# Kernel tuning notes

Hardware: AMD Instinct MI355X
Metric: run time of the kernel (lower is better)

The kernel has to match this reference:

```python
import jax
import jax.numpy as jnp
from jax import lax
import numpy as np

D_MODEL = 1024
BATCH = 16
SEQ = 256
DEPTH = 1
DEC_BATCH = 4
DEC_SEQ = 2048

GRID_W = 64
CHUNK = 64
RET_HEADS = 4
RET_DK = 128
RET_DV = 256
DN_HEADS = 4
DN_DK = 128
DN_DV = 256
CONV_WIDTH = 3
ROPE_BASE = 10000.0
EPS = 1e-6
D_FF = (((8 * D_MODEL + 2) // 3) + 255) // 256 * 256
RET_QK = RET_HEADS * RET_DK
RET_VW = RET_HEADS * RET_DV
DN_QK = DN_HEADS * DN_DK
DN_VW = DN_HEADS * DN_DV
DN_CONV_CH = 2 * DN_QK + DN_VW
IN_WIDTHS = (RET_QK, RET_QK, RET_VW, RET_VW, DN_QK, DN_QK, DN_VW, DN_VW, 2 * DN_HEADS, 2 * DN_HEADS, D_MODEL, D_MODEL)
IN_COLS = 2 * RET_QK + 2 * RET_VW + 2 * DN_QK + 2 * DN_VW + 4 * DN_HEADS + 2 * D_MODEL


def _split_cols(t, widths):
    idx, acc = [], 0
    for w in widths[:-1]:
        acc += w
        idx.append(acc)
    return jnp.split(t, idx, axis=-1)


def _rmsnorm(x, w):
    xf = x.astype(jnp.float32)
    y = xf * lax.rsqrt(jnp.mean(xf * xf, axis=-1, keepdims=True) + EPS)
    return (y * w.astype(jnp.float32)).astype(x.dtype)


def _l2norm(x):
    xf = x.astype(jnp.float32)
    return xf * lax.rsqrt(jnp.sum(xf * xf, axis=-1, keepdims=True) + EPS)


def _flip(t):
    return t[:, ::-1]


def _to_chunks(t):
    B, L = t.shape[:2]
    t = t.reshape((B, L // CHUNK, CHUNK) + t.shape[2:])
    perm = (1, 0, 3, 2) + tuple(range(4, t.ndim))
    return jnp.transpose(t, perm)


def _from_chunks(t):
    n, B, H, C, d = t.shape
    return jnp.transpose(t, (1, 0, 3, 2, 4)).reshape(B, n * C, H, d)


def _grid_rope(L):
    rows = L // GRID_W
    row_idx = jnp.repeat(jnp.arange(rows, dtype=jnp.float32), GRID_W)
    col_idx = (jnp.arange(L) % GRID_W).astype(jnp.float32)
    n_freq = RET_DK // 4
    freqs = ROPE_BASE ** (-jnp.arange(n_freq, dtype=jnp.float32) / n_freq)
    ang = jnp.concatenate([row_idx[:, None] * freqs, col_idx[:, None] * freqs], axis=-1)
    return jnp.cos(ang), jnp.sin(ang)


def _apply_rope(x, cos, sin):
    xp = x.astype(jnp.float32).reshape(x.shape[:-1] + (x.shape[-1] // 2, 2))
    x0, x1 = xp[..., 0], xp[..., 1]
    c, s = cos[None, :, None, :], sin[None, :, None, :]
    out = jnp.stack([x0 * c - x1 * s, x0 * s + x1 * c], axis=-1)
    return out.reshape(x.shape).astype(x.dtype)


def _short_conv(x, w):
    C = x.shape[-1]
    pad = CONV_WIDTH // 2
    return lax.conv_general_dilated(x, w[:, None, :].astype(x.dtype), window_strides=(1,), padding=[(pad, pad)], dimension_numbers=('NWC', 'WIO', 'NWC'), feature_group_count=C)


def _retention_chunked(q, k, v, log_gamma, s0):
    qc, kc, vc = (_to_chunks(t.astype(jnp.float32)) for t in (q, k, v))
    pos = jnp.arange(CHUNK, dtype=jnp.float32)
    diff = pos[:, None] - pos[None, :]
    lower = diff >= 0
    lg = log_gamma.astype(jnp.float32)[:, None, None]
    intra = jnp.where(lower, jnp.exp(lg * jnp.where(lower, diff, 0.0)), 0.0)
    q_dec = jnp.exp(lg[:, :, 0] * (pos + 1.0))
    k_dec = jnp.exp(lg[:, :, 0] * (CHUNK - 1.0 - pos))
    c_dec = jnp.exp(lg[:, 0, 0] * CHUNK)

    def step(S, inp):
        qi, ki, vi = inp
        scores = jnp.einsum('bhid,bhjd->bhij', qi, ki) * intra
        o = jnp.einsum('bhij,bhjv->bhiv', scores, vi) + jnp.einsum('bhid,bhdv->bhiv', qi, S) * q_dec[..., None]
        S = S * c_dec[:, None, None] + jnp.einsum('bhjd,bhjv->bhdv', ki * k_dec[..., None], vi)
        return S, o

    S, oc = lax.scan(step, s0.astype(jnp.float32), (qc, kc, vc))
    return _from_chunks(oc), S


def _gated_delta_chunked(q, k, v, beta, log_alpha, s0):
    qc, kc, vc = (_to_chunks(t.astype(jnp.float32)) for t in (q, k, v))
    bc, ac = _to_chunks(beta.astype(jnp.float32)), _to_chunks(log_alpha.astype(jnp.float32))
    tril = jnp.tril(jnp.ones((CHUNK, CHUNK), dtype=bool))
    strict = jnp.tril(jnp.ones((CHUNK, CHUNK), dtype=bool), -1)
    eye = jnp.eye(CHUNK, dtype=jnp.float32)

    def step(S, inp):
        qi, ki, vi, bi, ai = inp
        g = jnp.cumsum(ai, axis=-1)
        decay = jnp.exp(jnp.where(tril, g[..., :, None] - g[..., None, :], -jnp.inf))
        kb = ki * bi[..., None]
        a_mat = eye + jnp.where(strict, jnp.einsum('bhid,bhjd->bhij', kb, ki) * decay, 0.0)
        u = lax.linalg.triangular_solve(a_mat, vi * bi[..., None], left_side=True, lower=True, unit_diagonal=True)
        w = lax.linalg.triangular_solve(a_mat, kb * jnp.exp(g)[..., None], left_side=True, lower=True, unit_diagonal=True)
        v_new = u - jnp.einsum('bhcd,bhdv->bhcv', w, S)
        scores = jnp.einsum('bhid,bhjd->bhij', qi, ki) * decay
        o = jnp.einsum('bhcd,bhdv->bhcv', qi * jnp.exp(g)[..., None], S) + jnp.einsum('bhij,bhjv->bhiv', scores, v_new)
        g_last = g[..., -1:]
        S = S * jnp.exp(g_last)[..., None] + jnp.einsum('bhcd,bhcv->bhdv', ki * jnp.exp(g_last - g)[..., None], v_new)
        return S, o

    S, oc = lax.scan(step, s0.astype(jnp.float32), (qc, kc, vc, bc, ac))
    return _from_chunks(oc), S


def _token_mixers(h, p, s_ret0, s_dn0, rope):
    B, L, _ = h.shape
    proj = h @ p['w_in']
    r_q, r_k, r_v, r_g, d_q, d_k, d_v, d_z, d_b, d_a, g_r, g_d = _split_cols(proj, IN_WIDTHS)

    rq = r_q.reshape(B, L, RET_HEADS, RET_DK) * (RET_DK ** -0.5)
    rk = r_k.reshape(B, L, RET_HEADS, RET_DK)
    rv = r_v.reshape(B, L, RET_HEADS, RET_DV)
    if rope is not None:
        rq = _apply_rope(rq, rope[0], rope[1])
        rk = _apply_rope(rk, rope[0], rope[1])
    log_gamma = jax.nn.log_sigmoid(p['ret_decay_logit'].astype(jnp.float32))
    o_f, sr_f = _retention_chunked(rq, rk, rv, log_gamma[0], s_ret0[:, 0])
    o_b, sr_b = _retention_chunked(_flip(rq), _flip(rk), _flip(rv), log_gamma[1], s_ret0[:, 1])
    o_r = o_f + _flip(o_b)
    mu = jnp.mean(o_r, axis=-1, keepdims=True)
    var = jnp.mean(jnp.square(o_r - mu), axis=-1, keepdims=True)
    o_r = (o_r - mu) * lax.rsqrt(var + EPS) * p['ret_gn_w'].astype(jnp.float32).reshape(RET_HEADS, RET_DV)
    y_r = (jax.nn.silu(r_g) * o_r.reshape(B, L, RET_VW).astype(h.dtype)) @ p['w_ret_o']

    qkv = jax.nn.silu(_short_conv(jnp.concatenate([d_q, d_k, d_v], axis=-1), p['conv_w']))
    dq, dk, dv = _split_cols(qkv, (DN_QK, DN_QK, DN_VW))
    dq = _l2norm(dq.reshape(B, L, DN_HEADS, DN_DK)) * (DN_DK ** -0.5)
    dk = _l2norm(dk.reshape(B, L, DN_HEADS, DN_DK))
    dv = dv.reshape(B, L, DN_HEADS, DN_DV)
    beta = jax.nn.sigmoid(d_b.astype(jnp.float32)).reshape(B, L, 2, DN_HEADS)
    log_alpha = -jnp.exp(p['dn_a_log'].astype(jnp.float32)) * jax.nn.softplus(d_a.astype(jnp.float32).reshape(B, L, 2, DN_HEADS) + p['dn_dt_bias'].astype(jnp.float32))
    od_f, sd_f = _gated_delta_chunked(dq, dk, dv, beta[:, :, 0], log_alpha[:, :, 0], s_dn0[:, 0])
    od_b, sd_b = _gated_delta_chunked(_flip(dq), _flip(dk), _flip(dv), _flip(beta[:, :, 1]), _flip(log_alpha[:, :, 1]), s_dn0[:, 1])
    o_d = od_f + _flip(od_b)
    o_d = o_d * lax.rsqrt(jnp.mean(o_d * o_d, axis=-1, keepdims=True) + EPS) * p['dn_norm_w'].astype(jnp.float32)
    o_d = o_d * jax.nn.silu(d_z.astype(jnp.float32).reshape(B, L, DN_HEADS, DN_DV))
    y_d = o_d.reshape(B, L, DN_VW).astype(h.dtype) @ p['w_dn_o']

    merged = jax.nn.sigmoid(g_r) * y_r + jax.nn.sigmoid(g_d) * y_d
    out = merged @ p['w_out']
    return out, jnp.stack([sr_f, sr_b], axis=1), jnp.stack([sd_f, sd_b], axis=1)


def _layer(x, cond, s_ret0, s_dn0, rope, p):
    mod = (jax.nn.silu(cond) @ p['w_mod'] + p['b_mod'])[:, None, :]
    sh1, sc1, g1, sh2, sc2, g2 = jnp.split(mod, 6, axis=-1)
    nw = p['norm_w']
    h = _rmsnorm(x, nw[0]) * (1 + sc1) + sh1
    m, s_ret, s_dn = _token_mixers(h, p, s_ret0, s_dn0, rope)
    x = x + g1 * _rmsnorm(m, nw[1])
    h = _rmsnorm(x, nw[2]) * (1 + sc2) + sh2
    gate, up = jnp.split(h @ p['w_ffn_in'], 2, axis=-1)
    f = (jax.nn.silu(gate) * up) @ p['w_ffn_out']
    x = x + g2 * _rmsnorm(f, nw[3])
    return x, s_ret, s_dn


def setup_inputs(seed: int = 0) -> dict:
    key = jax.random.key(seed)
    ks = jax.random.split(key, 24)
    f32 = jnp.float32

    def nrm(k, shape, scale):
        return jax.random.normal(k, shape, f32) * scale

    heads_exp = 5.0 + jnp.arange(RET_HEADS, dtype=f32)
    ret_logit0 = jnp.log(jnp.exp2(heads_exp) - 1.0)
    dt = jnp.exp(jax.random.uniform(ks[12], (DEPTH, 2, DN_HEADS), f32, np.log(1e-3), np.log(1e-1)))
    return {
        'x_prompt': nrm(ks[0], (BATCH, SEQ, D_MODEL), 1.0),
        'x_sample': nrm(ks[1], (DEC_BATCH, DEC_SEQ, D_MODEL), 1.0),
        'c': nrm(ks[2], (DEC_BATCH, D_MODEL), 1.0),
        'state_ret': nrm(ks[3], (DEC_BATCH, DEPTH, 2, RET_HEADS, RET_DK, RET_DV), 0.1),
        'state_dn': nrm(ks[4], (DEC_BATCH, DEPTH, 2, DN_HEADS, DN_DK, DN_DV), 0.1),
        'c_ctx': nrm(ks[5], (D_MODEL,), 1.0),
        'w_mod': nrm(ks[6], (DEPTH, D_MODEL, 6 * D_MODEL), 0.5 * D_MODEL ** -0.5),
        'b_mod': nrm(ks[7], (DEPTH, 6 * D_MODEL), 0.02),
        'norm_w': 1.0 + nrm(ks[8], (DEPTH, 4, D_MODEL), 0.02),
        'w_in': nrm(ks[9], (DEPTH, D_MODEL, IN_COLS), D_MODEL ** -0.5),
        'conv_w': nrm(ks[10], (DEPTH, CONV_WIDTH, DN_CONV_CH), CONV_WIDTH ** -0.5),
        'ret_decay_logit': ret_logit0 + nrm(ks[11], (DEPTH, 2, RET_HEADS), 0.1),
        'ret_gn_w': 1.0 + nrm(ks[13], (DEPTH, RET_VW), 0.02),
        'dn_a_log': jnp.log(jax.random.uniform(ks[14], (DEPTH, 2, DN_HEADS), f32, 1.0, 16.0)),
        'dn_dt_bias': dt + jnp.log(-jnp.expm1(-dt)),
        'dn_norm_w': 1.0 + nrm(ks[15], (DEPTH, DN_DV), 0.02),
        'w_ret_o': nrm(ks[16], (DEPTH, RET_VW, D_MODEL), RET_VW ** -0.5),
        'w_dn_o': nrm(ks[17], (DEPTH, DN_VW, D_MODEL), DN_VW ** -0.5),
        'w_out': nrm(ks[18], (DEPTH, D_MODEL, D_MODEL), D_MODEL ** -0.5),
        'w_ffn_in': nrm(ks[19], (DEPTH, D_MODEL, 2 * D_FF), D_MODEL ** -0.5),
        'w_ffn_out': nrm(ks[20], (DEPTH, D_FF, D_MODEL), D_FF ** -0.5),
    }


def reference(x_prompt, x_sample, c, state_ret, state_dn, c_ctx, w_mod, b_mod, norm_w, w_in, conv_w, ret_decay_logit, ret_gn_w, dn_a_log, dn_dt_bias, dn_norm_w, w_ret_o, w_dn_o, w_out, w_ffn_in, w_ffn_out):
    rope = _grid_rope(x_sample.shape[1])
    ctx_cond = c_ctx[None, :]
    n_ctx = x_prompt.shape[0]
    zero_ret = jnp.zeros((n_ctx, 2, RET_HEADS, RET_DK, RET_DV), jnp.float32)
# ... rest of the reference not shown
```

## Files before the change

### kernel.hip

```cpp
#include <hip/hip_runtime.h>
#include <hip/hip_cooperative_groups.h>
#include <cstdio>
#include <cstdint>
namespace cg = cooperative_groups;

#define LAS __attribute__((address_space(3)))
typedef unsigned short bf16_t;
typedef short bf16x8 __attribute__((ext_vector_type(8)));
typedef float f32x4 __attribute__((ext_vector_type(4)));
typedef float f32x2 __attribute__((ext_vector_type(2)));
typedef unsigned u32x4 __attribute__((ext_vector_type(4)));
typedef unsigned u32x2 __attribute__((ext_vector_type(2)));

constexpr int D = 1024, MCTX = 4096, MLAT = 8192, MTOT = 12288, LCTX = 256, LLAT = 2048, NCTX = 16, NLAT = 4;
constexpr int NH = 4, DK = 128, DV = 256, DFF = 2816, INC = 8208;
constexpr float EPS = 1e-6f;
constexpr float QSCALE = 0.08838834764831845f;
constexpr int NTHREADS = 512, NWAVES = 8;
constexpr int LDS_BYTES = 135168;
constexpr int Q_RQ = 0, Q_RK = 512, Q_RV = 1024, Q_DQ = 2048, Q_DK = 2560, Q_DV = 3072, LDQ = 4096;
constexpr int G_RG = 0, G_DZ = 1024, G_GR = 2048, G_GD = 3072, LDG = 4096;
constexpr int C_RQ = 0, C_RG = 2048, C_DQ = 3072, C_DZ = 5120, C_DB = 6144, C_GR = 6160;

constexpr size_t MiB = 1u << 20;
constexpr size_t WS_MOD = 0;
constexpr size_t WS_ROPE = 128 * 1024;
constexpr size_t WS_BAR = 1152 * 1024;
constexpr size_t WS_BA = 1280 * 1024;
constexpr size_t WS_WQKV = 2 * MiB;
constexpr size_t WS_WGATE = 10 * MiB;
constexpr size_t WS_WRO = 18 * MiB, WS_WDO = 20 * MiB, WS_WOUT = 22 * MiB;
constexpr size_t WS_H = 24 * MiB;
constexpr size_t WS_QKV = 48 * MiB;
constexpr size_t WS_MATS_DN = 144 * MiB;
constexpr size_t WS_MATS_RT = 170 * MiB;
constexpr size_t WS_KB = 182 * MiB;
constexpr size_t WS_HALO = 194 * MiB;
constexpr size_t WS_O = 196 * MiB;
constexpr size_t WS_END = 244 * MiB;
constexpr size_t WS_AR = 144 * MiB, WS_AD = 168 * MiB, WS_MERGED = 144 * MiB;
constexpr size_t WS_WF1 = 144 * MiB, WS_WF2 = 155 * MiB;

struct Params {
  const float* in[21];
  float* out;
  unsigned char* ws;
};
enum { I_XP = 0, I_XS, I_C, I_SRET, I_SDN, I_CCTX, I_WMOD, I_BMOD, I_NORMW, I_WIN, I_CONVW, I_DECAY, I_GNW, I_ALOG, I_DTB, I_DNW, I_WRO, I_WDO, I_WOUT, I_WF1, I_WF2 };

__device__ __forceinline__ float bf2f(unsigned short b) { return __uint_as_float((unsigned)b << 16); }
__device__ __forceinline__ unsigned f2bf(float f) { unsigned u = __float_as_uint(f); return (u + 0x7fffu + ((u >> 16) & 1u)) >> 16; }
typedef __bf16 bfx2_t __attribute__((ext_vector_type(2)));
__device__ __forceinline__ unsigned pk2(float lo, float hi) { const f32x2 t = {lo, hi}; return __builtin_bit_cast(unsigned, __builtin_convertvector(t, bfx2_t)); }
__device__ __forceinline__ unsigned cvt_pk_bf16(float lo, float hi) { return pk2(lo, hi); }

__device__ __forceinline__ float lo_bf(unsigned w) { return __uint_as_float(w << 16); }
__device__ __forceinline__ float hi_bf(unsigned w) { return __uint_as_float(w & 0xffff0000u); }
__device__ __forceinline__ float siluf(float x) { return x * __builtin_amdgcn_rcpf(1.f + __expf(-x)); }
__device__ __forceinline__ float sigmf(float x) { return __builtin_amdgcn_rcpf(1.f + __expf(-x)); }
__device__ __forceinline__ float softplusf(float x) { return x > 20.f ? x : log1pf(expf(x)); }
__device__ __forceinline__ float wave_sum(float v) {
#pragma unroll
  for (int o = 1; o < 64; o <<= 1) v += __shfl_xor(v, o);
  return v;
}
__device__ __forceinline__ int lane_id() { return (int)__builtin_amdgcn_mbcnt_hi(~0u, __builtin_amdgcn_mbcnt_lo(~0u, 0u)); }
__device__ __forceinline__ int cond_of_row(int m) { return m < MCTX ? 0 : 1 + (m - MCTX) / LLAT; }
__device__ __forceinline__ const float* xrow(const Params& p, int m) { return m < MCTX ? p.in[I_XP] + (size_t)m * D : p.in[I_XS] + (size_t)(m - MCTX) * D; }


__device__ __forceinline__ int lane_id();
#define XB_TMO      128
#define XB_XCNT(j)  (256  + 64 * (j))
#define XB_XSUB(j)  (1280 + 64 * (j))
#define XB_XGEN(j)  (2304 + 64 * (j))
#define XB_TOP      3328
#define XB_TOPGEN   3392
#define XCD_BAR_WORDS 3456
#define XB_SPIN_CAP (1u << 18)
__device__ __forceinline__ unsigned xb_ld(unsigned* p)              { return __hip_atomic_load(p, __ATOMIC_RELAXED, __HIP_MEMORY_SCOPE_AGENT); }
__device__ __forceinline__ unsigned xb_add(unsigned* p, unsigned v) { return __hip_atomic_fetch_add(p, v, __ATOMIC_RELAXED, __HIP_MEMORY_SCOPE_AGENT); }
__device__ __forceinline__ unsigned xb_xcc_id() { return (unsigned)__builtin_amdgcn_s_getreg((3 << 11) | 20) & 0xFu; }
#define XB_SPIN(cond, bar) do { unsigned _sp = 0; while (cond) { __builtin_amdgcn_s_sleep(1); \
    if ((++_sp & 255u) == 0u) { if (xb_ld(&(bar)[XB_TMO])) break; if (_sp > XB_SPIN_CAP) { atomicAdd(&(bar)[XB_TMO], 1u); break; } } } } while (0)
struct XcdBarrier { unsigned* bar; unsigned x; volatile LAS unsigned* st; };
__device__ __forceinline__ XcdBarrier xcd_barrier_post(unsigned* bar, volatile LAS unsigned* st) {
  XcdBarrier b; b.bar = bar; b.x = xb_xcc_id(); b.st = st;
  if (threadIdx.x == 0) (void)xb_add(&bar[XB_XCNT(b.x)], 1u);
  return b;
}
__device__ __forceinline__ void xcd_barrier_complete(unsigned* bar, unsigned x, unsigned& nloc, unsigned& nx) {
  const unsigned G = gridDim.x * gridDim.y * gridDim.z;
  unsigned sum, cnt, mine, sp = 0u;
  for (;;) {
    sum = 0u; cnt = 0u; mine = 0u;
#pragma unroll
    for (unsigned j = 0; j < 16; ++j) { const unsigned c = xb_ld(&bar[XB_XCNT(j)]); sum += c; cnt += (c > 0u) ? 1u : 0u; mine = (j == x) ? c : mine; }
    if (sum == G) break;
    __builtin_amdgcn_s_sleep(1);
    if ((++sp & 255u) == 0u) { if (xb_ld(&bar[XB_TMO])) break; if (sp > XB_SPIN_CAP) { atomicAdd(&bar[XB_TMO], 1u); break; } }
  }
  nloc = mine > 0u ? mine : 1u; nx = cnt > 0u ? cnt : 1u;
}
__device__ __forceinline__ void xcd_barrier(const XcdBarrier& b, const int wave) {
  asm volatile("s_waitcnt vmcnt(0)" ::: "memory");
  __syncthreads();
  if (wave == 0 && lane_id() == 0) {
    unsigned* bar = b.bar;
    __builtin_amdgcn_s_waitcnt(0);
    unsigned nloc = b.st[0], nx = b.st[1];
    if (nloc == 0u) { xcd_barrier_complete(bar, b.x, nloc, nx); b.st[0] = nloc; b.st[1] = nx; }
    const unsigned old = xb_add(&bar[XB_XSUB(b.x)], 1u);
    const unsigned gen = old / nloc;
    if (old + 1u == (gen + 1u) * nloc) {
      __builtin_amdgcn_fence(__ATOMIC_RELEASE, "agent");
      asm volatile("s_waitcnt vmcnt(0)" ::: "memory");
      const unsigned og = xb_add(&bar[XB_TOP], 1u);
      const unsigned tg = og / nx;
      if (og + 1u == (tg + 1u) * nx) xb_add(&bar[XB_TOPGEN], 1u);
      else XB_SPIN(xb_ld(&bar[XB_TOPGEN]) == tg, bar);
      __builtin_amdgcn_fence(__ATOMIC_ACQUIRE, "agent");
      xb_add(&bar[XB_XGEN(b.x)], 1u);
      asm volatile("s_waitcnt vmcnt(0)" ::: "memory");
    } else {
      XB_SPIN(xb_ld(&bar[XB_XGEN(b.x)]) == gen, bar);
      __builtin_amdgcn_fence(__ATOMIC_ACQUIRE, "agent");
      asm volatile("s_waitcnt vmcnt(0)" ::: "memory");
    }
  }
  __syncthreads();
}

namespace pg8 {
constexpr int BM = 256, BK = 64, HALF = 128, HTB = HALF * BK * 2, STAGE_BYTES = 8 * HTB, NXCD = 8, WGM = 8;
__host__ __device__ __forceinline__ int lds_byte(int r, int c) { const int st = (r >> 4) * 2 + (c >> 5), rr = r & 15, cc = c & 31, ob = rr * 64 + cc * 2; return st * 1024 + (ob ^ (((ob >> 9) & 1) << 5)); }
__host__ __device__ __forceinline__ void stage_rc(int b, int& R, int& C) { const int st = b / 1024, sb = b % 1024, swz = sb ^ (((sb >> 9) & 1) << 5); R = (st >> 1) * 16 + swz / 64; C = (st & 1) * 32 + (swz % 64) / 2; }
__host__ __device__ __forceinline__ int perm32(int rho) { const int n = rho >> 4, i = rho & 15; return 8 * (i >> 2) + 4 * n + (i & 3); }
struct Unit { int pm, pn; };
struct Gemm { const bf16_t* A; const bf16_t* Bt; int M, N, K; };
struct StaticOrder {
  int nM, nN, nwg, G, c;
  __host__ __device__ void init(int M, int N, int G_, int c_) { nM = M / BM; nN = N / BM; nwg = nM * nN; G = G_; c = c_; }
  __host__ __device__ bool next(int i, Unit& u) const {
    const long L = (long)i * G + c; if (L >= nwg) return false;
    int wgid = (int)L; { const int q = nwg / NXCD, r = nwg % NXCD, xcd = wgid % NXCD, off = wgid / NXCD; wgid = (xcd < r ? xcd * (q + 1) : r * (q + 1) + (xcd - r) * q) + off; }
    const int nig = WGM * nN, gid = wgid / nig, fm = gid * WGM, gsz = (nM - fm) < WGM ? (nM - fm) : WGM;
    u.pm = fm + ((wgid % nig) % gsz); u.pn = (wgid % nig) / gsz; return true;
  }
  __device__ __forceinline__ void a_ready(const Unit&) const {}
  __device__ __forceinline__ void done(const Unit&) const {}
};

template <int MODE  > struct EpiBf16Act {
  static constexpr bool PERM = true, AFTER_DRAIN = false;
  bf16_t* O; int ldc;
  __device__ __forceinline__ void operator()(const f32x4 (&acc)[2][2][4][2], const Unit& u, int wr, int wc, int fr, int fq) const {
    const int row0 = u.pm * BM + wr * 64 + fr, col0 = u.pn * BM + wc * 32 + 8 * fq;
    const bool sg = u.pn >= 8;
#pragma unroll
    for (int ai = 0; ai < 2; ++ai)
#pragma unroll
      for (int m = 0; m < 4; ++m) { bf16_t* rowp = O + (size_t)(row0 + ai * HALF + m * 16) * ldc + col0;
#pragma unroll
        for (int bj = 0; bj < 2; ++bj) { f32x4 v0 = acc[ai][bj][m][0], v1 = acc[ai][bj][m][1];
          if (MODE == 1) {
#pragma unroll
            for (int i = 0; i < 4; ++i) { const float s0 = __builtin_amdgcn_rcpf(1.f + __expf(-v0[i])), s1 = __builtin_amdgcn_rcpf(1.f + __expf(-v1[i]));
              v0[i] = sg ? s0 : v0[i] * s0; v1[i] = sg ? s1 : v1[i] * s1; } }
          u32x4 w; w.x = cvt_pk_bf16(v0[0], v0[1]); w.y = cvt_pk_bf16(v0[2], v0[3]); w.z = cvt_pk_bf16(v1[0], v1[1]); w.w = cvt_pk_bf16(v1[2], v1[3]);
          *(u32x4*)(rowp + bj * HALF) = w; } }
  }
};
struct EpiQKV {
  static constexpr bool PERM = true, AFTER_DRAIN = false;
  bf16_t* O; int ldc; bf16_t* HALO;
  __device__ __forceinline__ void operator()(const f32x4 (&acc)[2][2][4][2], const Unit& u, int wr, int wc, int fr, int fq) const {
    const int row0 = u.pm * BM + wr * 64 + fr, col0 = u.pn * BM + wc * 32 + 8 * fq;
#pragma unroll
    for (int ai = 0; ai < 2; ++ai)
#pragma unroll
      for (int m = 0; m < 4; ++m) { const int row = row0 + ai * HALF + m * 16; bf16_t* rowp = O + (size_t)row * ldc + col0;
#pragma unroll
        for (int bj = 0; bj < 2; ++bj) { const f32x4 v0 = acc[ai][bj][m][0], v1 = acc[ai][bj][m][1];
          u32x4 w; w.x = cvt_pk_bf16(v0[0], v0[1]); w.y = cvt_pk_bf16(v0[2], v0[3]); w.z = cvt_pk_bf16(v1[0], v1[1]); w.w = cvt_pk_bf16(v1[2], v1[3]);
          *(u32x4*)(rowp + bj * HALF) = w;
          if (u.pn >= 8 && ((m == 0 && fr == 0) || (m == 3 && fr == 15)))
            *(u32x4*)(HALO + ((size_t)(row >> 6) * 2 + (m == 3 ? 1 : 0)) * 2048 + (col0 - 2048) + bj * HALF) = w; } }
  }
};
struct EpiGateMul {
  static constexpr bool PERM = true, AFTER_DRAIN = false;
  bf16_t* O; int ldc; const bf16_t* G; int ldg; const bf16_t* Add;
  __device__ __forceinline__ void operator()(const f32x4 (&acc)[2][2][4][2], const Unit& u, int wr, int wc, int fr, int fq) const {
    const int row0 = u.pm * BM + wr * 64 + fr, col0 = u.pn * BM + wc * 32 + 8 * fq;
#pragma unroll
    for (int ai = 0; ai < 2; ++ai)
#pragma unroll
      for (int m = 0; m < 4; ++m) { const size_t r = (size_t)(row0 + ai * HALF + m * 16);
#pragma unroll
        for (int bj = 0; bj < 2; ++bj) { const f32x4 v0 = acc[ai][bj][m][0], v1 = acc[ai][bj][m][1];
          const u32x4 g = *(const u32x4*)(G + r * ldg + col0 + bj * HALF);
          float o[8] = {v0[0] * lo_bf(g.x), v0[1] * hi_bf(g.x), v0[2] * lo_bf(g.y), v0[3] * hi_bf(g.y), v1[0] * lo_bf(g.z), v1[1] * hi_bf(g.z), v1[2] * lo_bf(g.w), v1[3] * hi_bf(g.w)};
          if (Add) { const u32x4 a = *(const u32x4*)(Add + r * ldc + col0 + bj * HALF);
            o[0] += lo_bf(a.x); o[1] += hi_bf(a.x); o[2] += lo_bf(a.y); o[3] += hi_bf(a.y); o[4] += lo_bf(a.z); o[5] += hi_bf(a.z); o[6] += lo_bf(a.w); o[7] += hi_bf(a.w); }
          u32x4 w; w.x = cvt_pk_bf16(o[0], o[1]); w.y = cvt_pk_bf16(o[2], o[3]); w.z = cvt_pk_bf16(o[4], o[5]); w.w = cvt_pk_bf16(o[6], o[7]);
          *(u32x4*)(O + r * ldc + col0 + bj * HALF) = w; } }
  }
};
struct EpiF32 {
  static constexpr bool PERM = false, AFTER_DRAIN = false;
  float* O; int ldc;
  __device__ __forceinline__ void operator()(const f32x4 (&acc)[2][2][4][2], const Unit& u, int wr, int wc, int fr, int fq) const {
    const int row0 = u.pm * BM + wr * 64 + fr, col0 = u.pn * BM + wc * 32 + 4 * fq;
#pragma unroll
    for (int ai = 0; ai < 2; ++ai)
#pragma unroll
      for (int m = 0; m < 4; ++m) { float* rowp = O + (size_t)(row0 + ai * HALF + m * 16) * ldc + col0;
#pragma unroll
        for (int bj = 0; bj < 2; ++bj)
#pragma unroll
          for (int n = 0; n < 2; ++n) *(f32x4*)(rowp + bj * HALF + n * 16) = acc[ai][bj][m][n]; }
  }
};
struct EpiSwiGLU {
  static constexpr bool PERM = true, AFTER_DRAIN = false;
  bf16_t* O; int ldc;
  __device__ __forceinline__ void operator()(const f32x4 (&acc)[2][2][4][2], const Unit& u, int wr, int wc, int fr, int fq) const {
    const int row0 = u.pm * BM + wr * 64 + fr, col0 = u.pn * HALF + wc * 32 + 8 * fq;
#pragma unroll
    for (int ai = 0; ai < 2; ++ai)
#pragma unroll
      for (int m = 0; m < 4; ++m) { bf16_t* rowp = O + (size_t)(row0 + ai * HALF + m * 16) * ldc + col0;
        float o[8];
#pragma unroll
        for (int n = 0; n < 2; ++n)
#pragma unroll
          for (int i = 0; i < 4; ++i) { const float g = acc[ai][0][m][n][i], up = acc[ai][1][m][n][i]; o[4 * n + i] = g * __builtin_amdgcn_rcpf(1.f + __expf(-g)) * up; }
        u32x4 w; w.x = cvt_pk_bf16(o[0], o[1]); w.y = cvt_pk_bf16(o[2], o[3]); w.z = cvt_pk_bf16(o[4], o[5]); w.w = cvt_pk_bf16(o[6], o[7]);
        *(u32x4*)rowp = w; }
  }
};

template <class Epi, class Sched, bool ALIGN_EPI = false, bool SP2 = false>
__device__ __forceinline__ void gemm_phase(LAS unsigned char* lds, const Gemm g, const Sched& S, const Epi& E, const int wid) {
  int lane_o = lane_id(); asm volatile("" : "+v"(lane_o));
  const int lane = lane_o, tid = (wid << 6) | lane, wr = wid >> 2, wc = wid & 3, fr = lane & 15, fq = lane >> 4;
  const int K = g.K, nt = K / BK;
  unsigned voffA[2], voffB[2];
#pragma unroll
  for (int i = 0; i < 2; ++i) { int R, C; stage_rc(tid * 16 + i * 8192, R, C); const int Rb = Epi::PERM ? ((R & ~31) + perm32(R & 31)) : R;
    voffA[i] = (unsigned)(R * K + C) * 2u; voffB[i] = (unsigned)(Rb * K + C) * 2u; }
  const size_t kstep = (size_t)(BK * 2);
  const size_t hstep = (size_t)HALF * K * 2;
  const size_t tstep = 2 * hstep;
  const unsigned ldsw = (unsigned)wid * 1024u;
  const int aoff = lds_byte(wr * 64 + fr, fq * 8), boff = lds_byte(wc * 32 + fr, fq * 8);
#define PG8_SA(b, h) (((b) * 2 + (h)) * HTB)
#define PG8_SB(b, h) ((4 + (b) * 2 + (h)) * HTB)
#define PG8_STAGE(bufoff, gbase, voff) do { _Pragma("unroll") for (int _i = 0; _i < 2; ++_i) \
    __builtin_amdgcn_global_load_lds((const unsigned*)((const char*)(gbase) + (voff)[_i]), (LAS unsigned*)(lds + (bufoff) + ldsw + _i * 8192), 16, 0, 0); } while (0)
#define PG8_LDA(dst, b, h) do { _Pragma("unroll") for (int m = 0; m < 4; ++m) _Pragma("unroll") for (int k = 0; k < 2; ++k) dst[m][k] = *(const LAS bf16x8*)(lds + PG8_SA(b, h) + aoff + m * 2048 + k * 1024); } while (0)
#define PG8_LDB(dst, b, h) do { _Pragma("unroll") for (int n = 0; n < 2; ++n) _Pragma("unroll") for (int k = 0; k < 2; ++k) dst[n][k] = *(const LAS bf16x8*)(lds + PG8_SB(b, h) + boff + n * 2048 + k * 1024); } while (0)
#define PG8_MMA(ai, bj, At, Bt) do { __builtin_amdgcn_s_setprio(1); _Pragma("unroll") for (int m = 0; m < 4; ++m) _Pragma("unroll") for (int n = 0; n < 2; ++n) _Pragma("unroll") for (int k = 0; k < 2; ++k) \
    acc[ai][bj][m][n] = __builtin_amdgcn_mfma_f32_16x16x32_bf16(Bt[n][k], At[m][k], acc[ai][bj][m][n], 0, 0, 0); __builtin_amdgcn_s_setprio(0); } while (0)
#define PG8_WAIT_V(n) asm volatile("s_waitcnt vmcnt(" #n ")" ::: "memory")
#define PG8_WAIT_L(n) asm volatile("s_waitcnt lgkmcnt(" #n ")" ::: "memory")
#define PG8_BAR __builtin_amdgcn_s_barrier()
#define PG8_SCHED __builtin_amdgcn_sched_barrier(0)
  Unit cur, nxt; int ui = 0;
  if (!S.next(0, cur)) return;
  f32x4 acc[2][2][4][2];
#pragma unroll
  for (int a = 0; a < 2; ++a)
#pragma unroll
    for (int b = 0; b < 2; ++b)
#pragma unroll
      for (int m = 0; m < 4; ++m)
#pragma unroll
        for (int n = 0; n < 2; ++n) acc[a][b][m][n] = (f32x4){0.f, 0.f, 0.f, 0.f};
  bf16x8 At[4][2], B0[2][2], B1[2][2];
  const char* cA = (const char*)g.A + (size_t)cur.pm * tstep; const char* cB = (const char*)g.Bt + (size_t)cur.pn * tstep;
  S.a_ready(cur);
  if constexpr (SP2) {
    PG8_STAGE(PG8_SB(0, 0), cB, voffB); PG8_STAGE(PG8_SB(0, 1), cB + hstep, voffB); PG8_STAGE(PG8_SA(0, 0), cA, voffA); PG8_STAGE(PG8_SA(0, 1), cA + hstep, voffA);
    if (wr == 1) PG8_BAR;
    PG8_WAIT_V(2); PG8_BAR;
    PG8_STAGE(PG8_SB(1, 0), cB + kstep, voffB); PG8_STAGE(PG8_SA(1, 0), cA + kstep, voffA); PG8_STAGE(PG8_SB(1, 1), cB + hstep + kstep, voffB);
    PG8_WAIT_V(6); PG8_BAR;
  } else {
    PG8_STAGE(PG8_SB(0, 0), cB, voffB); PG8_STAGE(PG8_SA(0, 0), cA, voffA); PG8_STAGE(PG8_SB(0, 1), cB + hstep, voffB); PG8_STAGE(PG8_SA(0, 1), cA + hstep, voffA);
    if (wr == 1) PG8_BAR;
    PG8_WAIT_V(4); PG8_BAR;
    PG8_STAGE(PG8_SB(1, 0), cB + kstep, voffB); PG8_STAGE(PG8_SA(1, 0), cA + kstep, voffA); PG8_STAGE(PG8_SB(1, 1), cB + hstep + kstep, voffB);
    PG8_WAIT_V(6); PG8_BAR;
  }
  for (;;) {
    const bool has_next = S.next(ui + 1, nxt);
    const char* nA = has_next ? (const char*)g.A + (size_t)nxt.pm * tstep : cA; const char* nB = has_next ? (const char*)g.Bt + (size_t)nxt.pn * tstep : cB;
    for (int t = 0; t < nt; t += 2) {
      const bool last = (t == nt - 2);
      const char* a1 = cA + (size_t)(t + 1) * kstep;
      const char* a2 = last ? nA : cA + (size_t)(t + 2) * kstep; const char* b2 = last ? nB : cB + (size_t)(t + 2) * kstep;
      const char* a3 = a2 + kstep; const char* b3 = b2 + kstep;
      if (last && has_next) S.a_ready(nxt);
      if constexpr (SP2) {
        PG8_LDB(B0, 0, 0); PG8_LDB(B1, 0, 1); PG8_SCHED; PG8_LDA(At, 0, 0); PG8_STAGE(PG8_SA(1, 1), a1 + hstep, voffA);
        PG8_WAIT_V(8); PG8_WAIT_L(0); PG8_BAR; PG8_MMA(0, 0, At, B0); PG8_MMA(0, 1, At, B1); PG8_BAR; PG8_SCHED;
        PG8_LDA(At, 0, 1); PG8_STAGE(PG8_SB(0, 0), b2, voffB); PG8_STAGE(PG8_SB(0, 1), b2 + hstep, voffB); PG8_STAGE(PG8_SA(0, 0), a2, voffA);
        PG8_WAIT_V(8); PG8_WAIT_L(0); PG8_BAR; PG8_MMA(1, 0, At, B0); PG8_MMA(1, 1, At, B1); PG8_BAR; PG8_SCHED;
        PG8_LDB(B0, 1, 0); PG8_LDB(B1, 1, 1); PG8_SCHED; PG8_LDA(At, 1, 0); PG8_STAGE(PG8_SA(0, 1), a2 + hstep, voffA);
        PG8_WAIT_V(8); PG8_WAIT_L(0); PG8_BAR; PG8_MMA(0, 0, At, B0); PG8_MMA(0, 1, At, B1); PG8_BAR; PG8_SCHED;
        PG8_LDA(At, 1, 1); PG8_STAGE(PG8_SB(1, 0), b3, voffB); PG8_STAGE(PG8_SB(1, 1), b3 + hstep, voffB); PG8_STAGE(PG8_SA(1, 0), a3, voffA);
        PG8_WAIT_V(8); PG8_WAIT_L(0); PG8_BAR; PG8_MMA(1, 0, At, B0); PG8_MMA(1, 1, At, B1); PG8_BAR; PG8_SCHED;
      } else {
        PG8_LDB(B0, 0, 0); PG8_SCHED; PG8_LDA(At, 0, 0); PG8_STAGE(PG8_SA(1, 1), a1 + hstep, voffA);
        PG8_WAIT_L(8); PG8_BAR; PG8_WAIT_L(0); PG8_MMA(0, 0, At, B0); PG8_BAR; PG8_SCHED;
        PG8_LDB(B1, 0, 1); PG8_STAGE(PG8_SB(0, 0), b2, voffB);
        PG8_BAR; PG8_WAIT_L(0); PG8_MMA(0, 1, At, B1); PG8_BAR;
        PG8_LDA(At, 0, 1); PG8_STAGE(PG8_SA(0, 0), a2, voffA);
        PG8_BAR; PG8_WAIT_L(0); PG8_MMA(1, 0, At, B0); PG8_BAR; PG8_SCHED;
        PG8_STAGE(PG8_SB(0, 1), b2 + hstep, voffB);
        PG8_WAIT_V(6); PG8_BAR; PG8_MMA(1, 1, At, B1); PG8_BAR;
        PG8_LDB(B0, 1, 0); PG8_SCHED; PG8_LDA(At, 1, 0); PG8_STAGE(PG8_SA(0, 1), a2 + hstep, voffA);
        PG8_WAIT_L(8); PG8_BAR; PG8_WAIT_L(0); PG8_MMA(0, 0, At, B0); PG8_BAR; PG8_SCHED;
        PG8_LDB(B1, 1, 1); PG8_STAGE(PG8_SB(1, 0), b3, voffB);
        PG8_BAR; PG8_WAIT_L(0); PG8_MMA(0, 1, At, B1); PG8_BAR;
        PG8_LDA(At, 1, 1); PG8_STAGE(PG8_SA(1, 0), a3, voffA);
        PG8_BAR; PG8_WAIT_L(0); PG8_MMA(1, 0, At, B0); PG8_BAR; PG8_SCHED;
        PG8_STAGE(PG8_SB(1, 1), b3 + hstep, voffB);
        PG8_WAIT_V(6); PG8_BAR; PG8_MMA(1, 1, At, B1); PG8_BAR;
      }
    }
    if constexpr (ALIGN_EPI) { if (wr == 0) PG8_BAR; }
    if constexpr (!Epi::AFTER_DRAIN) { E(acc, cur, wr, wc, fr, fq); S.done(cur); }
    if (!has_next) break;
#pragma unroll
    for (int a = 0; a < 2; ++a)
#pragma unroll
      for (int b = 0; b < 2; ++b)
#pragma unroll
        for (int m = 0; m < 4; ++m)
#pragma unroll
          for (int n = 0; n < 2; ++n) acc[a][b][m][n] = (f32x4){0.f, 0.f, 0.f, 0.f};
    cur = nxt; cA = nA; cB = nB; ++ui;
    if constexpr (ALIGN_EPI) { if (wr == 1) PG8_BAR; }
  }
  PG8_WAIT_V(0);
  if constexpr (!ALIGN_EPI) { if (wr == 0) PG8_BAR; }
  PG8_BAR;
#undef PG8_SA
#undef PG8_SB
#undef PG8_STAGE
#undef PG8_LDA
#undef PG8_LDB
#undef PG8_MMA
#undef PG8_WAIT_V
#undef PG8_WAIT_L
#undef PG8_BAR
#undef PG8_SCHED
}
}

typedef float f32x16 __attribute__((ext_vector_type(16)));
typedef float f32x8 __attribute__((ext_vector_type(8)));
typedef short s16x4 __attribute__((ext_vector_type(4)));
typedef __bf16 bfx8 __attribute__((ext_vector_type(8)));
#define MFMA32(a, b, c) __builtin_amdgcn_mfma_f32_32x32x16_bf16((a), (b), (c), 0, 0, 0)
__device__ __forceinline__ bf16x8 cvt8(f32x8 t) { return __builtin_bit_cast(bf16x8, __builtin_convertvector(t, bfx8)); }
__device__ __forceinline__ bf16x8 pack8(const f32x16& x, int s) {
  const f32x8 t = {x[8 * s], x[8 * s + 1], x[8 * s + 2], x[8 * s + 3], x[8 * s + 4], x[8 * s + 5], x[8 * s + 6], x[8 * s + 7]};
  return cvt8(t);
}
__device__ __forceinline__ f32x16 zero16() { f32x16 z; for (int i = 0; i < 16; ++i) z[i] = 0.f; return z; }
__device__ __forceinline__ unsigned off_b(unsigned row, unsigned ch) { return 256u * row + 16u * (ch ^ (((row & 3u) << 2) | ((row >> 2) & 3u))); }
__device__ __forceinline__ int swap12(int p) { return ((p & 1) << 1) | (p >> 1); }
__device__ __forceinline__ bf16x8 lds_rd128(LAS unsigned char* lds, unsigned off) { return *(const LAS bf16x8*)(lds + off); }
__device__ __forceinline__ bf16x8 lds_tr2(LAS unsigned char* lds, unsigned off_lo, unsigned off_hi) {
  const s16x4 lo = __builtin_amdgcn_ds_read_tr16_b64_v4i16((LAS s16x4*)(lds + off_lo));
  const s16x4 hi = __builtin_amdgcn_ds_read_tr16_b64_v4i16((LAS s16x4*)(lds + off_hi));
  return __builtin_shufflevector(lo, hi, 0, 1, 2, 3, 4, 5, 6, 7);
}
__device__ __forceinline__ void glds16(const void* g, LAS unsigned char* l) {
  unsigned keep; const unsigned dst = __builtin_amdgcn_readfirstlane((unsigned)(size_t)l);
  asm volatile("s_mov_b32 %0, m0\n\ts_mov_b32 m0, %2\n\ts_nop 0\n\tglobal_load_lds_dwordx4 %1, off\n\ts_mov_b32 m0, %0" : "=&s"(keep) : "v"(g), "s"(dst) : "memory");
}
__device__ __forceinline__ unsigned rowfrag_off(int lane, int mt, int ks) { return off_b(32 * mt + (lane & 31), 2 * ks + (lane >> 5)); }
__device__ __forceinline__ unsigned vtr_off(int lane, int cb, int ks, int sec) {
  const int g = lane >> 4, i = lane & 15, hh = g >> 1, half16 = g & 1, qq = i >> 2, p = i & 3;
  const int row = 16 * ks + 4 * hh + 8 * sec + qq, col = cb + 16 * half16 + 4 * p;
  return off_b(row, col >> 3) + (col & 7) * 2;
}
__device__ __forceinline__ unsigned ktr_off(int lane, int mt, int ks, int sec) {
  const int g = lane >> 4, i = lane & 15, hh = g >> 1, half16 = g & 1, qq = i >> 2, p = i & 3;
  const int row = 16 * ks + 4 * hh + 8 * sec + qq, col = 32 * mt + 16 * half16 + 4 * swap12(p);
  return off_b(row, col >> 3) + (col & 7) * 2;
}
__device__ __forceinline__ int crow(int reg, int h) { return (reg & 3) + 8 * (reg >> 2) + 4 * h; }
__device__ __forceinline__ int srow(int reg, int h) { return 16 * (reg >> 3) + 8 * h + 4 * ((reg >> 2) & 1) + (reg & 3); }
__device__ __forceinline__ void rowscale(f32x16& a, const LAS float* vec, int h, float sgn) {
#pragma unroll
// ... 479 lines not shown
          SB_;
          S_UPDATE(Bc, egl);
          SB_;
        } else {
          f32x16 oa[2]; oa[0] = zero16(); oa[1] = zero16();
          ROWS_T(oa, SC_Q);
          SB_;
          LOAD_BV();
          bf16x8 tf[8];
#pragma unroll
          for (int i = 0; i < 8; ++i) tf[i] = lds_rd128(B + SC_M, i * 1024 + ln * 16);
#pragma unroll
          for (int nt = 0; nt < 2; ++nt) oa[nt] = oa[nt] * qdec[32 * nt + (ln & 31)];
#pragma unroll
          for (int ks = 0; ks < 4; ++ks)
#pragma unroll
            for (int nt = 0; nt < 2; ++nt) oa[nt] = MFMA32(Bv[ks], tf[nt * 4 + ks], oa[nt]);
          SB_;
          { bf16_t* obt = O + ((size_t)gc * 64 + (ln & 31)) * D + h * DV + 128 * half + cb + 4 * (ln >> 5); STORE_OT(oa); }
          SB_;
          S_UPDATE(Bv, c64);
          SB_;
        }
#undef SB_
#undef STORE_O
#undef LOAD_BV
#undef ROWS_AB
#undef ROWS_T
#undef STORE_OT
#undef S_UPDATE
      }
      if (!lat && act) {
        int ln3 = lane_id(); asm volatile("" : "+v"(ln3)); const int hl3 = ln3 >> 5;
        float* so = (type ? NS_DN : NS_RET) + ((((size_t)sq * 2 + dir) * NH + h) * DK) * DV + 128 * half + cb + (ln3 & 31);
#pragma unroll
        for (int mt = 0; mt < 4; ++mt)
#pragma unroll
          for (int reg = 0; reg < 16; ++reg) so[(size_t)(32 * mt + srow(reg, hl3)) * DV] = S[mt][reg];
      }
    }
  }
  GRID_BARRIER();

  bf16_t* GATES = QKV;
  {
    pg8::Gemm g{HB, WGATE, MTOT, 4096, D}; pg8::StaticOrder S; S.init(MTOT, 4096, G, bid);
    pg8::EpiBf16Act<1> E{GATES, LDG};
    pg8::gemm_phase<pg8::EpiBf16Act<1>, pg8::StaticOrder, true, true>(lds, g, S, E, wave);
  }
  GRID_BARRIER();

  bf16_t* AR = (bf16_t*)(ws + WS_AR); bf16_t* AD = (bf16_t*)(ws + WS_AD);
  {
    PHASE_TID();
    for (int m = gw; m < MTOT; m += ngw) {
      u32x2 rf[4], rb[4], df[4], db[4], gr[4], gd[4]; f32x4 gw4[4];
#pragma unroll
      for (int h = 0; h < 4; ++h) { const size_t base = (size_t)m * D + h * DV + 4 * lane;
        rf[h] = *(const u32x2*)(ORF + base); rb[h] = *(const u32x2*)(ORB + base); df[h] = *(const u32x2*)(ODF + base); db[h] = *(const u32x2*)(ODB + base);
        gr[h] = *(const u32x2*)(GATES + (size_t)m * LDG + G_RG + h * DV + 4 * lane); gd[h] = *(const u32x2*)(GATES + (size_t)m * LDG + G_DZ + h * DV + 4 * lane);
        gw4[h] = *(const f32x4*)(p.in[I_GNW] + h * DV + 4 * lane); }
      const f32x4 dw4 = *(const f32x4*)(p.in[I_DNW] + 4 * lane);
      float v[4][4], u[4][4], mu[4], rs[4], rd[4];
#pragma unroll
      for (int h = 0; h < 4; ++h) { v[h][0] = lo_bf(rf[h].x) + lo_bf(rb[h].x); v[h][1] = hi_bf(rf[h].x) + hi_bf(rb[h].x); v[h][2] = lo_bf(rf[h].y) + lo_bf(rb[h].y); v[h][3] = hi_bf(rf[h].y) + hi_bf(rb[h].y);
        u[h][0] = lo_bf(df[h].x) + lo_bf(db[h].x); u[h][1] = hi_bf(df[h].x) + hi_bf(db[h].x); u[h][2] = lo_bf(df[h].y) + lo_bf(db[h].y); u[h][3] = hi_bf(df[h].y) + hi_bf(db[h].y);
        mu[h] = (v[h][0] + v[h][1]) + (v[h][2] + v[h][3]); rd[h] = (u[h][0] * u[h][0] + u[h][1] * u[h][1]) + (u[h][2] * u[h][2] + u[h][3] * u[h][3]); }
#pragma unroll
      for (int o = 1; o < 64; o <<= 1) {
#pragma unroll
        for (int h = 0; h < 4; ++h) { mu[h] += __shfl_xor(mu[h], o); rd[h] += __shfl_xor(rd[h], o); } }
#pragma unroll
      for (int h = 0; h < 4; ++h) { mu[h] *= (1.f / DV); float q = 0.f;
#pragma unroll
        for (int e = 0; e < 4; ++e) { v[h][e] -= mu[h]; q += v[h][e] * v[h][e]; }
        rs[h] = q; }
#pragma unroll
      for (int o = 1; o < 64; o <<= 1) {
#pragma unroll
        for (int h = 0; h < 4; ++h) rs[h] += __shfl_xor(rs[h], o); }
#pragma unroll
      for (int h = 0; h < 4; ++h) { const size_t base = (size_t)m * D + h * DV + 4 * lane;
        const float r1 = rsqrtf(rs[h] * (1.f / DV) + EPS), r2 = rsqrtf(rd[h] * (1.f / DV) + EPS);
        u32x2 o; o.x = pk2(lo_bf(gr[h].x) * (v[h][0] * r1 * gw4[h].x), hi_bf(gr[h].x) * (v[h][1] * r1 * gw4[h].y)); o.y = pk2(lo_bf(gr[h].y) * (v[h][2] * r1 * gw4[h].z), hi_bf(gr[h].y) * (v[h][3] * r1 * gw4[h].w));
        *(u32x2*)(AR + base) = o;
        o.x = pk2(u[h][0] * r2 * dw4.x * lo_bf(gd[h].x), u[h][1] * r2 * dw4.y * hi_bf(gd[h].x)); o.y = pk2(u[h][2] * r2 * dw4.z * lo_bf(gd[h].y), u[h][3] * r2 * dw4.w * hi_bf(gd[h].y));
        *(u32x2*)(AD + base) = o; }
    }
  }
  GRID_BARRIER();

  bf16_t* T1 = HB;
  {
    pg8::Gemm g{AR, WRO, MTOT, D, D}; pg8::StaticOrder S; S.init(MTOT, D, G, bid);
    pg8::EpiGateMul E{T1, D, GATES + G_GR, LDG, nullptr};
    pg8::gemm_phase<pg8::EpiGateMul, pg8::StaticOrder, true, true>(lds, g, S, E, wave);
  }
  bf16_t* MERGED = T1;
  {
    pg8::Gemm g{AD, WDO, MTOT, D, D}; pg8::StaticOrder S; S.init(MTOT, D, G, bid);
    pg8::EpiGateMul E{MERGED, D, GATES + G_GD, LDG, T1};
    pg8::gemm_phase<pg8::EpiGateMul, pg8::StaticOrder, true, true>(lds, g, S, E, wave);
  }
  GRID_BARRIER();
  bf16_t* M1 = (bf16_t*)(ws + WS_O);
  bf16_t* X1B = (bf16_t*)(ws + WS_O + 24 * MiB);
  {
    pg8::Gemm g{MERGED, WOUT, MTOT, D, D}; pg8::StaticOrder S; S.init(MTOT, D, G, bid);
    pg8::EpiBf16Act<0> E{M1, D};
    pg8::gemm_phase<pg8::EpiBf16Act<0>, pg8::StaticOrder, true, true>(lds, g, S, E, wave);
  }
  GRID_BARRIER();

  bf16_t* WF1 = (bf16_t*)(ws + WS_WF1); bf16_t* WF2 = (bf16_t*)(ws + WS_WF2);
  {
    PHASE_TID();
    LAS float* scr = (LAS float*)(lds + wave * 16384);
    transpose_matrix(p.in[I_WF1], 2 * DFF, D, 2 * DFF, WF1, [](int n) { const int pn = n >> 8, w = n & 255; return w < 128 ? 128 * pn + w : DFF + 128 * pn + (w - 128); }, scr, gw, ngw, lane);
    transpose_matrix(p.in[I_WF2], D, DFF, D, WF2, [](int n) { return n; }, scr, gw, ngw, lane);
    const float* nw1 = p.in[I_NORMW] + D; const float* nw2 = p.in[I_NORMW] + 2 * D;
    for (int m0 = gw; m0 < MTOT; m0 += 2 * ngw) {
      f32x4 v[2][4], xv[2][4], g1v[2][4]; float s[2] = {0.f, 0.f};
#pragma unroll
      for (int u = 0; u < 2; ++u) { const int m = (m0 + u * ngw < MTOT) ? m0 + u * ngw : m0; const float* xr = xrow(p, m); const float* md = MOD + (size_t)cond_of_row(m) * 6 * D; const bf16_t* mr = M1 + (size_t)m * D;
#pragma unroll
        for (int j = 0; j < 4; ++j) { const int c0 = 4 * lane + 256 * j; { const u32x2 mw = *(const u32x2*)(mr + c0); v[u][j] = (f32x4){lo_bf(mw.x), hi_bf(mw.x), lo_bf(mw.y), hi_bf(mw.y)}; } xv[u][j] = *(const f32x4*)(xr + c0); g1v[u][j] = *(const f32x4*)(md + 2 * D + c0); } }
#pragma unroll
      for (int u = 0; u < 2; ++u)
#pragma unroll
        for (int j = 0; j < 4; ++j) s[u] += (v[u][j].x * v[u][j].x + v[u][j].y * v[u][j].y) + (v[u][j].z * v[u][j].z + v[u][j].w * v[u][j].w);
#pragma unroll
      for (int o = 1; o < 64; o <<= 1) { s[0] += __shfl_xor(s[0], o); s[1] += __shfl_xor(s[1], o); }
      float s2[2] = {0.f, 0.f};
#pragma unroll
      for (int u = 0; u < 2; ++u) { const int m = m0 + u * ngw; const float r = rsqrtf(s[u] * (1.f / D) + EPS);
#pragma unroll
        for (int j = 0; j < 4; ++j) { const int c0 = 4 * lane + 256 * j;
          v[u][j] = xv[u][j] + g1v[u][j] * (v[u][j] * r * *(const f32x4*)(nw1 + c0));
          if (m < MTOT) { u32x2 xo; xo.x = pk2(v[u][j].x, v[u][j].y); xo.y = pk2(v[u][j].z, v[u][j].w); *(u32x2*)(X1B + (size_t)m * D + c0) = xo; }
          s2[u] += (v[u][j].x * v[u][j].x + v[u][j].y * v[u][j].y) + (v[u][j].z * v[u][j].z + v[u][j].w * v[u][j].w); } }
#pragma unroll
      for (int o = 1; o < 64; o <<= 1) { s2[0] += __shfl_xor(s2[0], o); s2[1] += __shfl_xor(s2[1], o); }
#pragma unroll
      for (int u = 0; u < 2; ++u) { const int m = m0 + u * ngw; if (m >= MTOT) continue; const float* md = MOD + (size_t)cond_of_row(m) * 6 * D; const float r2 = rsqrtf(s2[u] * (1.f / D) + EPS);
#pragma unroll
        for (int j = 0; j < 4; ++j) { const int c0 = 4 * lane + 256 * j;
          const f32x4 h = v[u][j] * r2 * *(const f32x4*)(nw2 + c0) * (*(const f32x4*)(md + 4 * D + c0) + 1.f) + *(const f32x4*)(md + 3 * D + c0);
          u32x2 o; o.x = pk2(h.x, h.y); o.y = pk2(h.z, h.w); *(u32x2*)(HB + (size_t)m * D + c0) = o; } }
    }
  }
  GRID_BARRIER();

  bf16_t* ACT = QKV;
  {
    pg8::Gemm g{HB, WF1, MTOT, 2 * DFF, D}; pg8::StaticOrder S; S.init(MTOT, 2 * DFF, G, bid);
    pg8::EpiSwiGLU E{ACT, DFF};
    pg8::gemm_phase<pg8::EpiSwiGLU, pg8::StaticOrder, true, true>(lds, g, S, E, wave);
  }
  GRID_BARRIER();
  bf16_t* F = (bf16_t*)(ws + WS_O);
  {
    pg8::Gemm g{ACT, WF2, MTOT, D, DFF}; pg8::StaticOrder S; S.init(MTOT, D, G, bid);
    pg8::EpiBf16Act<0> E{F, D};
    pg8::gemm_phase<pg8::EpiBf16Act<0>, pg8::StaticOrder, true, true>(lds, g, S, E, wave);
  }
  GRID_BARRIER();
  {
    PHASE_TID();
    const float* nw3 = p.in[I_NORMW] + 3 * D;
    for (int m0 = gw; m0 < MTOT; m0 += 2 * ngw) {
      f32x4 v[2][4], xv[2][4], gv[2][4]; float s[2] = {0.f, 0.f};
#pragma unroll
      for (int u = 0; u < 2; ++u) { const int m = (m0 + u * ngw < MTOT) ? m0 + u * ngw : m0; const float* md = MOD + (size_t)cond_of_row(m) * 6 * D; const bf16_t* fr = F + (size_t)m * D; const bf16_t* xrow1 = X1B + (size_t)m * D;
#pragma unroll
        for (int j = 0; j < 4; ++j) { const int c0 = 4 * lane + 256 * j; { const u32x2 fw = *(const u32x2*)(fr + c0); v[u][j] = (f32x4){lo_bf(fw.x), hi_bf(fw.x), lo_bf(fw.y), hi_bf(fw.y)}; } { const u32x2 xw = *(const u32x2*)(xrow1 + c0); xv[u][j] = (f32x4){lo_bf(xw.x), hi_bf(xw.x), lo_bf(xw.y), hi_bf(xw.y)}; } gv[u][j] = *(const f32x4*)(md + 5 * D + c0); } }
#pragma unroll
      for (int u = 0; u < 2; ++u)
#pragma unroll
        for (int j = 0; j < 4; ++j) s[u] += (v[u][j].x * v[u][j].x + v[u][j].y * v[u][j].y) + (v[u][j].z * v[u][j].z + v[u][j].w * v[u][j].w);
#pragma unroll
      for (int o = 1; o < 64; o <<= 1) { s[0] += __shfl_xor(s[0], o); s[1] += __shfl_xor(s[1], o); }
#pragma unroll
      for (int u = 0; u < 2; ++u) { const int m = m0 + u * ngw; if (m >= MTOT) continue; const float r = rsqrtf(s[u] * (1.f / D) + EPS); float* orow = p.out + (size_t)m * D;
#pragma unroll
        for (int j = 0; j < 4; ++j) { const int c0 = 4 * lane + 256 * j; *(f32x4*)(orow + c0) = xv[u][j] + gv[u][j] * (v[u][j] * r * *(const f32x4*)(nw3 + c0)); } }
    }
  }
}

extern "C" void kernel_launch(void* const* d_in, const int* in_sizes, int n_in, void* d_out, int out_size, void* d_ws, size_t ws_size, hipStream_t stream) {
  static int grid_blocks = 0;
  if (!grid_blocks) {
    int dev = 0, cus = 0, per_cu = 0;
    (void)hipGetDevice(&dev);
    (void)hipDeviceGetAttribute(&cus, hipDeviceAttributeMultiprocessorCount, dev);
    (void)hipFuncSetAttribute((const void*)fwd_megakernel, hipFuncAttributeMaxDynamicSharedMemorySize, LDS_BYTES);
    (void)hipOccupancyMaxActiveBlocksPerMultiprocessor(&per_cu, (const void*)fwd_megakernel, NTHREADS, LDS_BYTES);
    if (per_cu < 1) per_cu = 1;
    grid_blocks = cus * per_cu;
    if (n_in != 21 || ws_size < WS_END) fprintf(stderr, "kernel_launch: unexpected n_in %d / ws_size %zu\n", n_in, ws_size);
    fprintf(stderr, "kernel_launch: cus %d per_cu %d grid %d ws %zu out %d\n", cus, per_cu, grid_blocks, ws_size, out_size);
  }
  (void)hipMemsetAsync((unsigned char*)d_ws + WS_BAR, 0, 16384, stream);
  Params p{};
  for (int i = 0; i < 21; ++i) p.in[i] = (const float*)d_in[i];
  p.out = (float*)d_out; p.ws = (unsigned char*)d_ws;
  void* args[] = {&p};
  hipError_t e = hipLaunchCooperativeKernel((const void*)fwd_megakernel, dim3(grid_blocks), dim3(NTHREADS), args, LDS_BYTES, stream);
  if (e != hipSuccess) fprintf(stderr, "cooperative launch failed: %s (grid %d)\n", hipGetErrorString(e), grid_blocks);
}
```

Before: 881.4 us.

## Split FFN tail tiles: overlap last W1 rows with W2, split-K the tail

When the grid has at least 228 blocks, the FFN up-projection and down-projection run on the first 46 row tiles under the normal schedule. A dedicated group of 44 blocks computes the last two row tiles of the up-projection alongside the main down-projection, synchronises through a local counter, then computes those tiles' down-projection as a 3-way split-K. Partial results go to a new workspace buffer and are summed in the final norm phase. The aim is to shrink the tile-quantisation tail of both GEMMs on a grid that does not divide the tile count evenly. The cost is extra partial-sum traffic, a spin wait with a timeout break, and the rounding of bf16 partials before they are summed.

```diff
diff --git a/kernel.hip b/kernel.hip
--- a/kernel.hip
+++ b/kernel.hip
@@ -37,7 +37,8 @@
 constexpr size_t WS_KB = 182 * MiB;
 constexpr size_t WS_HALO = 194 * MiB;
 constexpr size_t WS_O = 196 * MiB;
-constexpr size_t WS_END = 244 * MiB;
+constexpr size_t WS_F1 = 244 * MiB;
+constexpr size_t WS_END = 246 * MiB;
 constexpr size_t WS_AR = 144 * MiB, WS_AD = 168 * MiB, WS_MERGED = 144 * MiB;
 constexpr size_t WS_WF1 = 144 * MiB, WS_WF2 = 155 * MiB;
 
@@ -137,7 +138,13 @@
 __host__ __device__ __forceinline__ void stage_rc(int b, int& R, int& C) { const int st = b / 1024, sb = b % 1024, swz = sb ^ (((sb >> 9) & 1) << 5); R = (st >> 1) * 16 + swz / 64; C = (st & 1) * 32 + (swz % 64) / 2; }
 __host__ __device__ __forceinline__ int perm32(int rho) { const int n = rho >> 4, i = rho & 15; return 8 * (i >> 2) + 4 * n + (i & 3); }
 struct Unit { int pm, pn; };
-struct Gemm { const bf16_t* A; const bf16_t* Bt; int M, N, K; };
+struct Gemm { const bf16_t* A; const bf16_t* Bt; int M, N, K; int ld; };
+struct OneUnit {
+  int pm, pn;
+  __device__ __forceinline__ bool next(int i, Unit& u) const { if (i != 0) return false; u.pm = pm; u.pn = pn; return true; }
+  __device__ __forceinline__ void a_ready(const Unit&) const {}
+  __device__ __forceinline__ void done(const Unit&) const {}
+};
 struct StaticOrder {
   int nM, nN, nwg, G, c;
   __host__ __device__ void init(int M, int N, int G_, int c_) { nM = M / BM; nN = N / BM; nwg = nM * nN; G = G_; c = c_; }
@@ -245,7 +252,7 @@
 __device__ __forceinline__ void gemm_phase(LAS unsigned char* lds, const Gemm g, const Sched& S, const Epi& E, const int wid) {
   int lane_o = lane_id(); asm volatile("" : "+v"(lane_o));
   const int lane = lane_o, tid = (wid << 6) | lane, wr = wid >> 2, wc = wid & 3, fr = lane & 15, fq = lane >> 4;
-  const int K = g.K, nt = K / BK;
+  const int K = g.ld ? g.ld : g.K, nt = g.K / BK;
   unsigned voffA[2], voffB[2];
 #pragma unroll
   for (int i = 0; i < 2; ++i) { int R, C; stage_rc(tid * 16 + i * 8192, R, C); const int Rb = Epi::PERM ? ((R & ~31) + perm32(R & 31)) : R;
@@ -1031,17 +1038,49 @@
   GRID_BARRIER();
 
   bf16_t* ACT = QKV;
-  {
-    pg8::Gemm g{HB, WF1, MTOT, 2 * DFF, D}; pg8::StaticOrder S; S.init(MTOT, 2 * DFF, G, bid);
+  const bool TAIL_SPLIT = G >= 228;
+  constexpr int MT_MAIN = 46, M_MAIN = MT_MAIN * 256;
+  {
+    const int M8 = TAIL_SPLIT ? M_MAIN : MTOT;
+    pg8::Gemm g{HB, WF1, M8, 2 * DFF, D}; pg8::StaticOrder S; S.init(M8, 2 * DFF, G, bid);
     pg8::EpiSwiGLU E{ACT, DFF};
     pg8::gemm_phase<pg8::EpiSwiGLU, pg8::StaticOrder, true, true>(lds, g, S, E, wave);
   }
   GRID_BARRIER();
-  bf16_t* F = (bf16_t*)(ws + WS_O);
-  {
-    pg8::Gemm g{ACT, WF2, MTOT, D, DFF}; pg8::StaticOrder S; S.init(MTOT, D, G, bid);
+  bf16_t* F = (bf16_t*)(ws + WS_O); bf16_t* F1 = (bf16_t*)(ws + WS_F1);
+  if (!TAIL_SPLIT || bid < MT_MAIN * 4) {
+    const int M9 = TAIL_SPLIT ? M_MAIN : MTOT;
+    pg8::Gemm g{ACT, WF2, M9, D, DFF}; pg8::StaticOrder S; S.init(M9, D, G, bid);
     pg8::EpiBf16Act<0> E{F, D};
     pg8::gemm_phase<pg8::EpiBf16Act<0>, pg8::StaticOrder, true, true>(lds, g, S, E, wave);
+  } else if (bid < MT_MAIN * 4 + 44) {
+    const int j = bid - MT_MAIN * 4;
+    {
+      pg8::Gemm g{HB, WF1, MTOT, 2 * DFF, D}; pg8::OneUnit S{MT_MAIN + j / 22, j % 22};
+      pg8::EpiSwiGLU E{ACT, DFF};
+      pg8::gemm_phase<pg8::EpiSwiGLU, pg8::OneUnit, true, true>(lds, g, S, E, wave);
+    }
+    asm volatile("s_waitcnt vmcnt(0)" ::: "memory");
+    __syncthreads();
+    if (wave == 0 && lane_id() == 0) {
+      unsigned* cnt = (unsigned*)(p.ws + WS_BAR + 14336);
+      __builtin_amdgcn_fence(__ATOMIC_RELEASE, "agent");
+      asm volatile("s_waitcnt vmcnt(0)" ::: "memory");
+      __hip_atomic_fetch_add(cnt, 1u, __ATOMIC_RELAXED, __HIP_MEMORY_SCOPE_AGENT);
+      if (j < 24) {
+        unsigned sp = 0;
+        while (__hip_atomic_load(cnt, __ATOMIC_RELAXED, __HIP_MEMORY_SCOPE_AGENT) < 44u) { __builtin_amdgcn_s_sleep(2); if (++sp > (1u << 22)) break; }
+        __builtin_amdgcn_fence(__ATOMIC_ACQUIRE, "agent");
+        asm volatile("s_waitcnt vmcnt(0)" ::: "memory");
+      }
+    }
+    __syncthreads();
+    if (j < 24) {
+      const int un = j / 3, kp = j % 3, k0 = kp == 0 ? 0 : (kp == 1 ? 1024 : 1920), kl = kp == 0 ? 1024 : 896;
+      pg8::Gemm g{ACT + k0, WF2 + k0, MTOT, D, kl, DFF}; pg8::OneUnit S{MT_MAIN + (un >> 2), un & 3};
+      pg8::EpiBf16Act<0> E{kp ? F1 + (size_t)(kp - 1) * 512 * D - (size_t)M_MAIN * D : F, D};
+      pg8::gemm_phase<pg8::EpiBf16Act<0>, pg8::OneUnit, true, true>(lds, g, S, E, wave);
+    }
   }
   GRID_BARRIER();
   {
@@ -1050,9 +1089,9 @@
     for (int m0 = gw; m0 < MTOT; m0 += 2 * ngw) {
       f32x4 v[2][4], xv[2][4], gv[2][4]; float s[2] = {0.f, 0.f};
 #pragma unroll
-      for (int u = 0; u < 2; ++u) { const int m = (m0 + u * ngw < MTOT) ? m0 + u * ngw : m0; const float* md = MOD + (size_t)cond_of_row(m) * 6 * D; const bf16_t* fr = F + (size_t)m * D; const bf16_t* xrow1 = X1B + (size_t)m * D;
-#pragma unroll
-        for (int j = 0; j < 4; ++j) { const int c0 = 4 * lane + 256 * j; { const u32x2 fw = *(const u32x2*)(fr + c0); v[u][j] = (f32x4){lo_bf(fw.x), hi_bf(fw.x), lo_bf(fw.y), hi_bf(fw.y)}; } { const u32x2 xw = *(const u32x2*)(xrow1 + c0); xv[u][j] = (f32x4){lo_bf(xw.x), hi_bf(xw.x), lo_bf(xw.y), hi_bf(xw.y)}; } gv[u][j] = *(const f32x4*)(md + 5 * D + c0); } }
+      for (int u = 0; u < 2; ++u) { const int m = (m0 + u * ngw < MTOT) ? m0 + u * ngw : m0; const float* md = MOD + (size_t)cond_of_row(m) * 6 * D; const bf16_t* fr = F + (size_t)m * D; const bf16_t* xrow1 = X1B + (size_t)m * D; const bf16_t* f1r = (TAIL_SPLIT && m >= M_MAIN) ? F1 + (size_t)(m - M_MAIN) * D : nullptr;
+#pragma unroll
+        for (int j = 0; j < 4; ++j) { const int c0 = 4 * lane + 256 * j; { const u32x2 fw = *(const u32x2*)(fr + c0); v[u][j] = (f32x4){lo_bf(fw.x), hi_bf(fw.x), lo_bf(fw.y), hi_bf(fw.y)}; if (f1r) { const u32x2 gw2 = *(const u32x2*)(f1r + c0), gw3 = *(const u32x2*)(f1r + 512 * D + c0); v[u][j] += (f32x4){lo_bf(gw2.x), hi_bf(gw2.x), lo_bf(gw2.y), hi_bf(gw2.y)} + (f32x4){lo_bf(gw3.x), hi_bf(gw3.x), lo_bf(gw3.y), hi_bf(gw3.y)}; } } { const u32x2 xw = *(const u32x2*)(xrow1 + c0); xv[u][j] = (f32x4){lo_bf(xw.x), hi_bf(xw.x), lo_bf(xw.y), hi_bf(xw.y)}; } gv[u][j] = *(const f32x4*)(md + 5 * D + c0); } }
 #pragma unroll
       for (int u = 0; u < 2; ++u)
 #pragma unroll
```

Measured after the change: 878.4 us. Within noise of the previous version (-0.3%).
